# Optimization experiments

Measured on AMD Instinct MI355X. Metric: run time of the kernel, lower is better.

## Reference

```python
"""Two-layer interleaved hybrid decoder trunk (causal).

Layer 0 uses token mixer A (causal multi-scale pooling, PoolFormer style),
layer 1 uses token mixer B (MoBA block-sparse attention with learned block
choice, QK-norm and rotary). Every layer is a single pre-RMSNorm sub-layer whose
input projection also yields a SiLU gate path (Mamba-block style widening) that
multiplies the mixer output before the output projection.

Inputs:  x (BATCH, SEQ, D_MODEL) float32 plus per-layer weights.
Output:  (BATCH, SEQ, D_MODEL) float32 residual stream after DEPTH layers.
"""
import jax, jax.numpy as jnp
from jax import lax

D_MODEL = 1024
BATCH = 2
SEQ = 8192
DEPTH = 2

EXPAND = 2
D_INNER = EXPAND * D_MODEL
POOL_WINDOWS = (2, 4, 8, 16)
N_POOL_GROUPS = len(POOL_WINDOWS)
POOL_GROUP_DIM = D_INNER // N_POOL_GROUPS
HEAD_DIM = 128
N_HEADS = D_INNER // HEAD_DIM
MOBA_BLOCK = 256
MOBA_TOPK = 3
Q_CHUNK = 16
ROPE_THETA = 10000.0
EPS = 1e-6


def rms_norm(x, g):
    xf = x.astype(jnp.float32)
    y = xf * lax.rsqrt(jnp.mean(xf * xf, axis=-1, keepdims=True) + EPS)
    return (y * g.astype(jnp.float32)).astype(x.dtype)


def rope(x):
    S = x.shape[2]
    inv = ROPE_THETA ** (-jnp.arange(0, HEAD_DIM, 2, dtype=jnp.float32) / HEAD_DIM)
    ang = jnp.arange(S, dtype=jnp.float32)[:, None] * inv[None, :]
    cos, sin = jnp.cos(ang), jnp.sin(ang)
    xf = x.astype(jnp.float32)
    x1, x2 = xf[..., : HEAD_DIM // 2], xf[..., HEAD_DIM // 2:]
    out = jnp.concatenate([x1 * cos - x2 * sin, x2 * cos + x1 * sin], axis=-1)
    return out.astype(x.dtype)


def pool_mixer(u, w_pool, pool_scale):
    B, S, _ = u.shape
    uf = u.astype(jnp.float32).reshape(B, S, N_POOL_GROUPS, POOL_GROUP_DIM)
    cs = jnp.cumsum(uf, axis=1)
    pos = jnp.arange(1, S + 1, dtype=jnp.float32)
    outs = []
    for g, w in enumerate(POOL_WINDOWS):
        cg = cs[:, :, g]
        lag = jnp.pad(cg, ((0, 0), (w, 0), (0, 0)))[:, :S]
        cnt = jnp.minimum(pos, float(w))[None, :, None]
        outs.append((cg - lag) / cnt - uf[:, :, g])
    pooled = jnp.stack(outs, axis=2).astype(u.dtype)
    mixed = jnp.einsum('bsgc,gcd->bsgd', pooled, w_pool).reshape(B, S, D_INNER)
    return mixed * pool_scale


def pool_layer(x, norm_g, w_in, w_pool, pool_scale, w_out):
    h = rms_norm(x, norm_g)
    u, z = jnp.split(h @ w_in, 2, axis=-1)
    y = pool_mixer(u, w_pool, pool_scale) * jax.nn.silu(z)
    return x + y @ w_out


def moba_attention(q, k, v):
    B, H, S, dh = q.shape
    nb = -(-S // MOBA_BLOCK)
    pad = nb * MOBA_BLOCK - S
    kp = jnp.pad(k, ((0, 0), (0, 0), (0, pad), (0, 0)))
    vp = jnp.pad(v, ((0, 0), (0, 0), (0, pad), (0, 0)))
    kb = kp.reshape(B, H, nb, MOBA_BLOCK, dh)
    vb = vp.reshape(B, H, nb, MOBA_BLOCK, dh)
    k_mean = jnp.mean(kb.astype(jnp.float32), axis=3)

    q_blk = jnp.arange(S) // MOBA_BLOCK
    gate = jnp.einsum('bhsd,bhnd->bhsn', q.astype(jnp.float32), k_mean)
    past = jnp.arange(nb)[None, :] < q_blk[:, None]
    gate = jnp.where(past, gate, -jnp.inf)
    n_sel = min(MOBA_TOPK, nb)
    _, sel = lax.top_k(gate, n_sel)
    sel_valid = sel < q_blk[:, None]

    nc = S // Q_CHUNK

    def to_chunks(t):
        return jnp.moveaxis(t.reshape(B, H, nc, Q_CHUNK, *t.shape[3:]), 2, 0)

    scale = HEAD_DIM ** -0.5
    gather = jax.vmap(jax.vmap(lambda blocks, idx: blocks[idx]))

    def chunk_fn(args):
        c, qc, selc, validc = args
        start = c * Q_CHUNK
        own = start // MOBA_BLOCK
        k_own = lax.dynamic_slice_in_dim(kp, own * MOBA_BLOCK, MOBA_BLOCK, axis=2)
        v_own = lax.dynamic_slice_in_dim(vp, own * MOBA_BLOCK, MOBA_BLOCK, axis=2)
        q_pos = start + jnp.arange(Q_CHUNK)
        k_pos = own * MOBA_BLOCK + jnp.arange(MOBA_BLOCK)
        s_own = jnp.einsum('bhqd,bhkd->bhqk', qc, k_own).astype(jnp.float32) * scale
        s_own = jnp.where(k_pos[None, :] <= q_pos[:, None], s_own, -jnp.inf)
        k_sel = gather(kb, selc)
        v_sel = gather(vb, selc)
        s_sel = jnp.einsum('bhqd,bhqnkd->bhqnk', qc, k_sel).astype(jnp.float32) * scale
        s_sel = jnp.where(validc[..., None], s_sel, -jnp.inf)
        s = jnp.concatenate([s_own, s_sel.reshape(B, H, Q_CHUNK, n_sel * MOBA_BLOCK)], axis=-1)
        p = jax.nn.softmax(s, axis=-1).astype(v.dtype)
        p_own = p[..., :MOBA_BLOCK]
        p_sel = p[..., MOBA_BLOCK:].reshape(B, H, Q_CHUNK, n_sel, MOBA_BLOCK)
        return (jnp.einsum('bhqk,bhkd->bhqd', p_own, v_own)
                + jnp.einsum('bhqnk,bhqnkd->bhqd', p_sel, v_sel))

    out = lax.map(chunk_fn, (jnp.arange(nc), to_chunks(q), to_chunks(sel), to_chunks(sel_valid)))
    return jnp.moveaxis(out, 0, 2).reshape(B, H, S, dh)


def moba_layer(x, norm_g, w_in, q_norm, k_norm, w_out):
    B, S, _ = x.shape
    h = rms_norm(x, norm_g)
    q, k, v, z = jnp.split(h @ w_in, 4, axis=-1)

    def heads(t):
        return t.reshape(B, S, N_HEADS, HEAD_DIM).transpose(0, 2, 1, 3)

    q = rope(rms_norm(heads(q), q_norm))
    k = rope(rms_norm(heads(k), k_norm))
    v = heads(v)
    o = moba_attention(q, k, v).transpose(0, 2, 1, 3).reshape(B, S, D_INNER)
    return x + (o * jax.nn.silu(z)) @ w_out


def setup_inputs(seed: int = 0) -> dict:
    key = jax.random.key(seed)
    ks = jax.random.split(key, 12)
    f32 = jnp.float32
    nrm = jax.random.normal
    x = nrm(ks[0], (BATCH, SEQ, D_MODEL), f32)
    norm0 = 1.0 + 0.02 * nrm(ks[1], (D_MODEL,), f32)
    w_in0 = nrm(ks[2], (D_MODEL, 2 * D_INNER), f32) * D_MODEL ** -0.5
    w_pool0 = nrm(ks[3], (N_POOL_GROUPS, POOL_GROUP_DIM, POOL_GROUP_DIM), f32) * POOL_GROUP_DIM ** -0.5
    pool_scale0 = 1.0 + 0.02 * nrm(ks[4], (D_INNER,), f32)
    w_out0 = nrm(ks[5], (D_INNER, D_MODEL), f32) * D_INNER ** -0.5
    norm1 = 1.0 + 0.02 * nrm(ks[6], (D_MODEL,), f32)
    w_in1 = nrm(ks[7], (D_MODEL, 4 * D_INNER), f32) * D_MODEL ** -0.5
    q_norm1 = 1.0 + 0.02 * nrm(ks[8], (HEAD_DIM,), f32)
    k_norm1 = 1.0 + 0.02 * nrm(ks[9], (HEAD_DIM,), f32)
    w_out1 = nrm(ks[10], (D_INNER, D_MODEL), f32) * D_INNER ** -0.5
    return {"x": x,
            "norm0": norm0, "w_in0": w_in0, "w_pool0": w_pool0,
            "pool_scale0": pool_scale0, "w_out0": w_out0,
            "norm1": norm1, "w_in1": w_in1, "q_norm1": q_norm1,
            "k_norm1": k_norm1, "w_out1": w_out1}


def reference(x, norm0, w_in0, w_pool0, pool_scale0, w_out0,
              norm1, w_in1, q_norm1, k_norm1, w_out1):
    layers = (
        (pool_layer, (norm0, w_in0, w_pool0, pool_scale0, w_out0)),
        (moba_layer, (norm1, w_in1, q_norm1, k_norm1, w_out1)),
    )
    for i in range(DEPTH):
        layer_fn, params = layers[i]
        x = layer_fn(x, *params)
    return x
```

## Files before the change

### kernel.hip

```cpp
#include <hip/hip_runtime.h>
#include <hip/hip_cooperative_groups.h>
#include <cstdio>
#include <cstdint>
namespace cg = cooperative_groups;

#define LAS __attribute__((address_space(3)))
typedef unsigned short bf16_t;
typedef short bf16x8 __attribute__((ext_vector_type(8)));
typedef float f32x4 __attribute__((ext_vector_type(4)));
typedef float f32x2 __attribute__((ext_vector_type(2)));
typedef unsigned u32x4 __attribute__((ext_vector_type(4)));
typedef unsigned u32x2 __attribute__((ext_vector_type(2)));

constexpr int SEQ = 8192, NBATCH = 2, M = NBATCH * SEQ, D = 1024, DI = 2048, NH = 16, HD = 128, BLK = 256, NB = SEQ / BLK;
constexpr int NG = 4, HG = NH / NG, GW = HG * HD;
constexpr float EPS = 1e-6f;
constexpr float QSCALE = 0.08838834764831845f * 1.4426950408889634f;

constexpr size_t MiB = 1u << 20;
constexpr size_t WS_CTL = 0, CTL_BYTES = 65536;
constexpr size_t WS_BAR = 8192;
constexpr size_t WS_KMEAN = 1 * MiB;
constexpr size_t WS_SEL = 2 * MiB;
constexpr size_t WS_LPART = 3 * MiB;
// ... 285 lines not shown
    for (;;) {
        sum = 0u; cnt = 0u; mine = 0u;
#pragma unroll
        for (unsigned j = 0; j < 16; ++j) { const unsigned c = xb_ld(&bar[XB_XCNT(j)]); sum += c; cnt += (c > 0u) ? 1u : 0u; mine = (j == x) ? c : mine; }
        if (sum == G) break;
        __builtin_amdgcn_s_sleep(1);
        if ((++sp & 255u) == 0u) { if (xb_ld(&bar[XB_TMO])) break; if (sp > XB_SPIN_CAP) { atomicAdd(&bar[XB_TMO], 1u); break; } }
    }
    nloc = mine > 0u ? mine : 1u; nx = cnt > 0u ? cnt : 1u;
}
__device__ __forceinline__ void xcd_barrier(const XcdBarrier& b) {
    asm volatile("s_waitcnt vmcnt(0)" ::: "memory");
    __syncthreads();
    if (threadIdx.x == 0) {
        unsigned* bar = b.bar;
        __builtin_amdgcn_s_waitcnt(0);
        unsigned nloc = b.st[0], nx = b.st[1];
        if (nloc == 0u) { xcd_barrier_complete(bar, b.x, nloc, nx); b.st[0] = nloc; b.st[1] = nx; }
        const unsigned old = xb_add(&bar[XB_XSUB(b.x)], 1u);
        const unsigned gen = old / nloc;
        if (old + 1u == (gen + 1u) * nloc) {
            __builtin_amdgcn_fence(__ATOMIC_RELEASE, "agent");
            asm volatile("s_waitcnt vmcnt(0)" ::: "memory");
            const unsigned og = xb_add(&bar[XB_TOP], 1u);
            const unsigned tg = og / nx;
            if (og + 1u == (tg + 1u) * nx) xb_add(&bar[XB_TOPGEN], 1u);
            else XB_SPIN(xb_ld(&bar[XB_TOPGEN]) == tg, bar);
            __builtin_amdgcn_fence(__ATOMIC_ACQUIRE, "agent");
            xb_add(&bar[XB_XGEN(b.x)], 1u);
            asm volatile("s_waitcnt vmcnt(0)" ::: "memory");
        } else {
            XB_SPIN(xb_ld(&bar[XB_XGEN(b.x)]) == gen, bar);
            __builtin_amdgcn_fence(__ATOMIC_ACQUIRE, "agent");
            asm volatile("s_waitcnt vmcnt(0)" ::: "memory");
        }
    }
    __syncthreads();
}

struct Args { const float* in[11]; float* out; unsigned char* ws; int ph_lo, ph_hi, coop, pad; };

__device__ __forceinline__ void transpose_item(const float* W, int K, int N, bf16_t* WT, LAS float* scr, int item, int lane) {
    const int nblk = N / 32, kb = item / nblk, nb = item % nblk, k0 = 64 * kb, n0 = 32 * nb;
#pragma unroll 8
    for (int i = 0; i < 32; ++i) { const int kk = 2 * i + (lane >> 5); scr[kk * 33 + (lane & 31)] = W[(size_t)(k0 + kk) * N + n0 + (lane & 31)]; }
    asm volatile("s_waitcnt lgkmcnt(0)" ::: "memory");
    const int c = lane & 7;
#pragma unroll
    for (int j = 0; j < 4; ++j) { const int n = (lane >> 3) + 8 * j; const LAS float* s = scr + (8 * c) * 33 + n;
        u32x4 o; o.x = cvt_pk_bf16(s[0 * 33], s[1 * 33]); o.y = cvt_pk_bf16(s[2 * 33], s[3 * 33]); o.z = cvt_pk_bf16(s[4 * 33], s[5 * 33]); o.w = cvt_pk_bf16(s[6 * 33], s[7 * 33]);
        *(u32x4*)(WT + (size_t)(n0 + n) * K + k0 + 8 * c) = o; }
    asm volatile("s_waitcnt lgkmcnt(0)" ::: "memory");
}
__device__ __forceinline__ void rms_row(const float* xrow, const float* gain, bf16_t* orow, int lane) {
    const f32x4* xr = (const f32x4*)xrow + lane; const f32x4* gr = (const f32x4*)gain + lane;
    f32x4 v[4]; float s = 0.f;
#pragma unroll
    for (int j = 0; j < 4; ++j) { v[j] = xr[64 * j]; s += (v[j].x * v[j].x + v[j].y * v[j].y) + (v[j].z * v[j].z + v[j].w * v[j].w); }
    const float rstd = 1.0f / sqrtf(wave_sum(s) * (1.f / D) + EPS);
    u32x2* o8 = (u32x2*)orow + lane;
#pragma unroll
    for (int j = 0; j < 4; ++j) { const f32x4 gg = gr[64 * j]; u32x2 w; w.x = cvt_pk_bf16(v[j].x * rstd * gg.x, v[j].y * rstd * gg.y); w.y = cvt_pk_bf16(v[j].z * rstd * gg.z, v[j].w * rstd * gg.w); o8[64 * j] = w; }
}
__device__ __forceinline__ void rope_entry(int idx, f32x2* tab) {
    const int pos = idx >> 6, i = idx & 63;
    const float inv = (float)exp2(-(double)(2 * i) * (13.287712379549449 / 128.0));
    const float angf = (float)pos * inv;
    const double a = (double)angf; const double q = rint(a * 0.6366197723675814); const double r = a - q * 1.5707963267948966;
    const double r2 = r * r;
    double sn = r * (1.0 - r2 / 6.0 * (1.0 - r2 / 20.0 * (1.0 - r2 / 42.0 * (1.0 - r2 / 72.0 * (1.0 - r2 / 110.0 * (1.0 - r2 / 156.0))))));
    double cs = 1.0 - r2 / 2.0 * (1.0 - r2 / 12.0 * (1.0 - r2 / 30.0 * (1.0 - r2 / 56.0 * (1.0 - r2 / 90.0 * (1.0 - r2 / 132.0)))));
    const int qi = ((int)q) & 3;
    double c2, s2;
    if (qi == 0) { c2 = cs; s2 = sn; } else if (qi == 1) { c2 = -sn; s2 = cs; } else if (qi == 2) { c2 = -cs; s2 = -sn; } else { c2 = sn; s2 = -cs; }
    tab[idx] = (f32x2){(float)c2, (float)s2};
}

__global__ void __launch_bounds__(NTHREADS, 2) mega_fwd(Args args) {
    extern __shared__ __attribute__((aligned(16))) unsigned char lds_raw[];
    LAS unsigned char* lds = (LAS unsigned char*)lds_raw;
    cg::grid_group grid = cg::this_grid();
    const int G = gridDim.x, bx = blockIdx.x;
    volatile LAS unsigned* bst = (volatile LAS unsigned*)(lds + LDS_BYTES - 16);
    if (threadIdx.x < 4) bst[threadIdx.x] = 0u;
    __syncthreads();
    XcdBarrier xbar; xbar.bar = (unsigned*)(args.ws + WS_BAR); xbar.x = 0; xbar.st = bst;
    if (args.coop) xbar = xcd_barrier_post((unsigned*)(args.ws + WS_BAR), bst);
    unsigned char* ws = args.ws;
#define XIN (args.in[0])
#define norm0 (args.in[1])
#define w_in0 (args.in[2])
#define w_pool0 (args.in[3])
#define pool_scale0 (args.in[4])
#define w_out0 (args.in[5])
#define norm1 (args.in[6])
#define w_in1 (args.in[7])
#define q_norm1 (args.in[8])
#define k_norm1 (args.in[9])
#define w_out1 (args.in[10])
    float* out = args.out;
#define WIN0 ((bf16_t*)(ws + WS_WIN0))
#define WP ((bf16_t*)(ws + WS_WP))
#define WOUT0 ((bf16_t*)(ws + WS_WOUT0))
#define WIN1 ((bf16_t*)(ws + WS_WIN1))
#define WOUT1 ((bf16_t*)(ws + WS_WOUT1))
#define H0 ((bf16_t*)(ws + WS_H0))
#define POOLED ((bf16_t*)(ws + WS_POOLED))
#define U ((bf16_t*)(ws + WS_U))
#define SZ0 ((bf16_t*)(ws + WS_SZ0))
#define H1 ((bf16_t*)(ws + WS_H1))
#define QG ((bf16_t*)(ws + WS_QG))
#define KG ((bf16_t*)(ws + WS_KG))
#define VG ((bf16_t*)(ws + WS_VG))
#define SZG ((bf16_t*)(ws + WS_SZG))
#define OPART ((bf16_t*)(ws + WS_OPART))
#define AT ((bf16_t*)(ws + WS_A))
#define KMEAN ((float*)(ws + WS_KMEAN))
#define SEL ((unsigned*)(ws + WS_SEL))
#define LPART ((float*)(ws + WS_LPART))
#define TAB ((f32x2*)(ws + WS_TAB))
#define LIST ((unsigned short*)(ws + WS_LIST))
#define CNT ((unsigned*)(ws + WS_CTL))
    const int lo = args.ph_lo, hi = args.ph_hi;
#define IN(k) (lo <= (k) && (k) < hi)
#define SYNC(k) do { if (IN(k) && IN((k) + 1) && args.coop) { if (args.coop == 2) grid.sync(); else xcd_barrier(xbar); } } while (0)
    {
        if (IN(0) && (PH_MASK & 1)) {
            int tid = threadIdx.x; asm volatile("" : "+v"(tid)); const int lane = tid & 63, wave = __builtin_amdgcn_readfirstlane(tid >> 6); (void)lane; (void)wave;
            LAS float* scr = (LAS float*)(lds + wave * 16384);
            const int gw = bx * 8 + wave, NGW = G * 8;
            constexpr int I0 = (D / 64) * (2 * DI / 32), IP = (512 / 64) * (512 / 32), I1 = (DI / 64) * (D / 32), I2 = (D / 64) * (4 * DI / 32), I3 = I1;
            constexpr int NITEMS = I0 + 4 * IP + I1 + I2 + I3;
            for (int it = gw; it < NITEMS; it += NGW) {
                int r = it;
                if (r < I0) { transpose_item(w_in0, D, 2 * DI, WIN0, scr, r, lane); continue; } r -= I0;
                if (r < 4 * IP) { const int gp = r / IP; transpose_item(w_pool0 + (size_t)gp * 512 * 512, 512, 512, WP + (size_t)gp * 512 * 512, scr, r - gp * IP, lane); continue; } r -= 4 * IP;
                if (r < I1) { transpose_item(w_out0, DI, D, WOUT0, scr, r, lane); continue; } r -= I1;
                if (r < I2) { transpose_item(w_in1, D, 4 * DI, WIN1, scr, r, lane); continue; } r -= I2;
                transpose_item(w_out1, DI, D, WOUT1, scr, r, lane);
            }
            for (int idx = bx * NTHREADS + tid; idx < SEQ * 64; idx += G * NTHREADS) rope_entry(idx, TAB);
            for (int m = gw; m < M; m += NGW) rms_row(XIN + (size_t)m * D, norm0, H0 + (size_t)m * D, lane);
        }
        SYNC(0);
        if (IN(1) && (PH_MASK & 2)) {
            int tid = threadIdx.x; asm volatile("" : "+v"(tid)); const int lane = tid & 63, wave = __builtin_amdgcn_readfirstlane(tid >> 6); (void)lane; (void)wave;
            pg8::Gemm<D, D, D> g{H0, WIN0}; pg8::StaticOrder S; S.init(M, 2 * DI, G, bx);
            pg8::EpiSplit<DI, 8, 1> E{U, SZ0, U, U}; pg8::MapPlain<D, D> MP;
            pg8::gemm_phase(lds, g, S, MP, E);
        }
        SYNC(1);
        if (IN(2) && (PH_MASK & 4)) {
            int tid = threadIdx.x; asm volatile("" : "+v"(tid)); const int lane = tid & 63, wave = __builtin_amdgcn_readfirstlane(tid >> 6); (void)lane; (void)wave;
            const int cgp = tid & 255, hh = tid >> 8, col = cgp * 8, w = 2 << (cgp >> 6);
            for (int unit = bx; unit < M / 64; unit += G) {
                const int r0 = unit * 64 + hh * 32, p0 = r0 & (SEQ - 1);
                float sum[8];
#pragma unroll
                for (int e = 0; e < 8; ++e) sum[e] = 0.f;
                for (int i = 1; i < w; ++i) { if (p0 - i >= 0) { const u32x4 v = *(const u32x4*)(U + (size_t)(r0 - i) * DI + col);
                    sum[0] += bf_lo(v.x); sum[1] += bf_hi(v.x); sum[2] += bf_lo(v.y); sum[3] += bf_hi(v.y); sum[4] += bf_lo(v.z); sum[5] += bf_hi(v.z); sum[6] += bf_lo(v.w); sum[7] += bf_hi(v.w); } }
                for (int t = 0; t < 32; ++t) {
                    const int p = p0 + t; const u32x4 v = *(const u32x4*)(U + (size_t)(r0 + t) * DI + col);
                    float c[8] = {bf_lo(v.x), bf_hi(v.x), bf_lo(v.y), bf_hi(v.y), bf_lo(v.z), bf_hi(v.z), bf_lo(v.w), bf_hi(v.w)};
                    const float rc = 1.0f / (float)((p + 1) < w ? (p + 1) : w);
                    float o[8];
#pragma unroll
                    for (int e = 0; e < 8; ++e) { sum[e] += c[e]; o[e] = sum[e] * rc - c[e]; }
                    u32x4 wv; wv.x = cvt_pk_bf16(o[0], o[1]); wv.y = cvt_pk_bf16(o[2], o[3]); wv.z = cvt_pk_bf16(o[4], o[5]); wv.w = cvt_pk_bf16(o[6], o[7]);
                    *(u32x4*)(POOLED + (size_t)(r0 + t) * DI + col) = wv;
                    if (p - w + 1 >= 0) { const u32x4 q = *(const u32x4*)(U + (size_t)(r0 + t - w + 1) * DI + col);
                        sum[0] -= bf_lo(q.x); sum[1] -= bf_hi(q.x); sum[2] -= bf_lo(q.y); sum[3] -= bf_hi(q.y); sum[4] -= bf_lo(q.z); sum[5] -= bf_hi(q.z); sum[6] -= bf_lo(q.w); sum[7] -= bf_hi(q.w); }
                }
            }
        }
        SYNC(2);
        if (IN(3) && (PH_MASK & 8)) {
            int tid = threadIdx.x; asm volatile("" : "+v"(tid)); const int lane = tid & 63, wave = __builtin_amdgcn_readfirstlane(tid >> 6); (void)lane; (void)wave;
            pg8::Gemm<DI, 512, 512> g{POOLED, WP}; pg8::StaticOrder S; S.init(M, DI, G, bx);
            pg8::EpiGate E{U, SZ0, pool_scale0}; pg8::MapPool MP;
            pg8::gemm_phase(lds, g, S, MP, E);
        }
        SYNC(3);
        if (IN(4) && (PH_MASK & 16)) {
            int tid = threadIdx.x; asm volatile("" : "+v"(tid)); const int lane = tid & 63, wave = __builtin_amdgcn_readfirstlane(tid >> 6); (void)lane; (void)wave;
            pg8::Gemm<DI, DI, DI> g{U, WOUT0}; pg8::StaticOrder S; S.init(M, D, G, bx);
            pg8::EpiRes E{XIN, out}; pg8::MapPlain<DI, DI> MP;
            pg8::gemm_phase(lds, g, S, MP, E);
        }
        SYNC(4);
        if (IN(5) && (PH_MASK & 32)) {
            int tid = threadIdx.x; asm volatile("" : "+v"(tid)); const int lane = tid & 63, wave = __builtin_amdgcn_readfirstlane(tid >> 6); (void)lane; (void)wave;
            const int gw = bx * 8 + wave, NGW = G * 8;
            for (int m = gw; m < M; m += NGW) rms_row(out + (size_t)m * D, norm1, H1 + (size_t)m * D, lane);
        }
        SYNC(5);
#pragma unroll
        for (int g = 0; g < NG; ++g) {
            const int pb = 6 + 3 * g;
            if (IN(pb) && (PH_MASK & 64)) {
            int tid = threadIdx.x; asm volatile("" : "+v"(tid)); const int lane = tid & 63, wave = __builtin_amdgcn_readfirstlane(tid >> 6); (void)lane; (void)wave;
                if (g > 0) { const int gc = g - 1;
                for (int idx = bx * NTHREADS + tid; idx < M * HG * 16; idx += G * NTHREADS) {
                    const int pair = idx >> 4, ch = idx & 15, m = pair >> 2, hl = pair & 3;
                    const unsigned sel = SEL[(size_t)m * NH + gc * HG + hl];
                    float o[8]; float l = LPART[(size_t)pair * 4 + 3];
                    { const u32x4 v = *(const u32x4*)(OPART + ((size_t)pair * 4 + 3) * HD + ch * 8);
                      o[0] = bf_lo(v.x); o[1] = bf_hi(v.x); o[2] = bf_lo(v.y); o[3] = bf_hi(v.y); o[4] = bf_lo(v.z); o[5] = bf_hi(v.z); o[6] = bf_lo(v.w); o[7] = bf_hi(v.w); }
#pragma unroll
                    for (int e = 0; e < 3; ++e) if (((sel >> (8 * e)) & 0xffu) != 0xffu) {
                        const u32x4 v = *(const u32x4*)(OPART + ((size_t)pair * 4 + e) * HD + ch * 8); l += LPART[(size_t)pair * 4 + e];
                        o[0] += bf_lo(v.x); o[1] += bf_hi(v.x); o[2] += bf_lo(v.y); o[3] += bf_hi(v.y); o[4] += bf_lo(v.z); o[5] += bf_hi(v.z); o[6] += bf_lo(v.w); o[7] += bf_hi(v.w); }
                    const float rl = 1.0f / l;
                                        u32x4 w; w.x = cvt_pk_bf16(o[0] * rl, o[1] * rl); w.y = cvt_pk_bf16(o[2] * rl, o[3] * rl);
                    w.z = cvt_pk_bf16(o[4] * rl, o[5] * rl); w.w = cvt_pk_bf16(o[6] * rl, o[7] * rl);
                    *(u32x4*)(AT + (size_t)m * DI + gc * GW + hl * HD + ch * 8) = w;
                }
                }
                pg8::Gemm<D, D, D> gm{H1, WIN1}; pg8::StaticOrder S; S.init(M, 4 * GW, G, bx);
                pg8::EpiQkvz E{QG, KG, VG, SZG, q_norm1, k_norm1, TAB, KMEAN + (size_t)g * 8 * NB * HD, lds + 131072}; pg8::MapQkvz MP{g};
                pg8::gemm_phase(lds, gm, S, MP, E);
            }
            SYNC(pb);
            if (IN(pb + 1) && (PH_MASK & 256)) {
            int tid = threadIdx.x; asm volatile("" : "+v"(tid)); const int lane = tid & 63, wave = __builtin_amdgcn_readfirstlane(tid >> 6); (void)lane; (void)wave;
                LAS float* km = (LAS float*)lds;
                LAS float* mv = (LAS float*)(lds + 16384);
                LAS int* mi = (LAS int*)(lds + 16384 + 3072);
                LAS unsigned* lcnt = (LAS unsigned*)(lds + 16384 + 6144);
                LAS unsigned* lbase = lcnt + 32;
                if (tid < 32) lcnt[tid] = 0u;
                __syncthreads();
#pragma unroll 1
                for (int unit = bx; unit < 8 * NB; unit += G) {
                    const int bh = unit >> 5, qb = unit & 31, b = bh >> 2, hl = bh & 3;
                    const int qi = tid & 255, hf = tid >> 8;
                    const int s = qb * BLK + qi; const size_t mrow = (size_t)b * SEQ + s;
                    if (qb > 0) {
                        u32x4 qv[16];
#pragma unroll
                        for (int c = 0; c < 16; ++c) qv[c] = *(const u32x4*)(QG + mrow * GW + hl * HD + c * 8);
                        for (int c = tid; c < qb * 32; c += NTHREADS) *(LAS f32x4*)(km + c * 4) = *(const f32x4*)(KMEAN + (size_t)(g * 8 + bh) * NB * HD + c * 4);
                        __syncthreads();
                        float v0 = -INFINITY, v1 = -INFINITY, v2 = -INFINITY; int i0 = 255, i1 = 255, i2 = 255;
#pragma unroll 1
                        for (int n = hf; n < qb; n += 2) {
                            float acc = 0.f;
#pragma unroll
                            for (int c = 0; c < 16; ++c) { const f32x4 ka = *(const LAS f32x4*)(km + n * 128 + c * 8), kb = *(const LAS f32x4*)(km + n * 128 + c * 8 + 4);
                                acc += bf_lo(qv[c].x) * ka.x + bf_hi(qv[c].x) * ka.y + bf_lo(qv[c].y) * ka.z + bf_hi(qv[c].y) * ka.w + bf_lo(qv[c].z) * kb.x + bf_hi(qv[c].z) * kb.y + bf_lo(qv[c].w) * kb.z + bf_hi(qv[c].w) * kb.w; }
                            if (acc > v0) { v2 = v1; i2 = i1; v1 = v0; i1 = i0; v0 = acc; i0 = n; }
                            else if (acc > v1) { v2 = v1; i2 = i1; v1 = acc; i1 = n; }
                            else if (acc > v2) { v2 = acc; i2 = n; }
                        }
                        if (hf == 1) { mv[qi * 3] = v0; mv[qi * 3 + 1] = v1; mv[qi * 3 + 2] = v2; mi[qi * 3] = i0; mi[qi * 3 + 1] = i1; mi[qi * 3 + 2] = i2; }
                        __syncthreads();
                        unsigned rk0 = 0, rk1 = 0, rk2 = 0;
                        if (hf == 0) {
#pragma unroll
                            for (int e = 0; e < 3; ++e) { const float acc = mv[qi * 3 + e]; const int n = mi[qi * 3 + e];
                                if (n < 255) {
                                    const bool g0 = acc > v0 || (acc == v0 && n < i0), g1 = acc > v1 || (acc == v1 && n < i1), g2 = acc > v2 || (acc == v2 && n < i2);
                                    if (g0) { v2 = v1; i2 = i1; v1 = v0; i1 = i0; v0 = acc; i0 = n; }
                                    else if (g1) { v2 = v1; i2 = i1; v1 = acc; i1 = n; }
                                    else if (g2) { v2 = acc; i2 = n; }
                                } }
                            SEL[mrow * NH + g * HG + hl] = (unsigned)i0 | ((unsigned)i1 << 8) | ((unsigned)i2 << 16);
                            if (i0 < 255) rk0 = atomicAdd((unsigned*)&lcnt[i0], 1u);
                            if (i1 < 255) rk1 = atomicAdd((unsigned*)&lcnt[i1], 1u);
                            if (i2 < 255) rk2 = atomicAdd((unsigned*)&lcnt[i2], 1u);
                        }
                        __syncthreads();
                        if (tid < 32) { const unsigned c = lcnt[tid]; lbase[tid] = c ? atomicAdd(&CNT[g * 256 + bh * NB + tid], c) : 0u; lcnt[tid] = 0u; }
                        __syncthreads();
                        if (hf == 0) {
                            if (i0 < 255) LIST[(size_t)(bh * NB + i0) * SEQ + lbase[i0] + rk0] = (unsigned short)(s | (0 << 13));
                            if (i1 < 255) LIST[(size_t)(bh * NB + i1) * SEQ + lbase[i1] + rk1] = (unsigned short)(s | (1 << 13));
                            if (i2 < 255) LIST[(size_t)(bh * NB + i2) * SEQ + lbase[i2] + rk2] = (unsigned short)(s | (2 << 13));
                        }
                        __syncthreads();
                    } else if (hf == 0) {
                        SEL[mrow * NH + g * HG + hl] = 0x00ffffffu;
                    }
                }
            }
            SYNC(pb + 1);
            if (IN(pb + 2) && (PH_MASK & 512)) {
            int tid = threadIdx.x; asm volatile("" : "+v"(tid)); const int lane = tid & 63, wave = __builtin_amdgcn_readfirstlane(tid >> 6); (void)lane; (void)wave;
                LAS unsigned char* Ks = lds;
                LAS unsigned char* Vt = lds + 256 * 272;
                LAS int* pre = (LAS int*)(lds + 256 * 272 + 128 * 528);
                LAS float* red = (LAS float*)(lds + 256 * 272 + 128 * 528 + 2048);
                {
                    float mq = 0.f, mk = 0.f;
                    if (tid < 128) { mq = fabsf(q_norm1[tid]); mk = fabsf(k_norm1[tid]); }
#pragma unroll
                    for (int o = 1; o < 64; o <<= 1) { mq = fmaxf(mq, __shfl_xor(mq, o)); mk = fmaxf(mk, __shfl_xor(mk, o)); }
                    if (lane == 0) { red[wave * 2] = mq; red[wave * 2 + 1] = mk; }
                    if (tid < 256) pre[tid + 1] = 1 + (int)((CNT[g * 256 + tid] + 255u) >> 8);
                    if (tid == 0) pre[0] = 0;
                    __syncthreads();
                    if (tid == 0) { int a = 0; for (int i = 1; i <= 256; ++i) { a += pre[i]; pre[i] = a; } }
                    __syncthreads();
                }
                const float MSH = 128.0f * QSCALE * fmaxf(red[0], red[2]) * fmaxf(red[1], red[3]) * 1.02f;
                const int total = pre[256];
                const int fr = lane & 15, fq = lane >> 4;
                const int istart = (int)(((long)total * bx) / G), iend = (int)(((long)total * (bx + 1)) / G);
                int cur_li = -1;
#pragma unroll 1
                for (int item = istart; item < iend; ++item) {
                    int loi = 0, hii = 256;
                    while (hii - loi > 1) { const int mid = (loi + hii) >> 1; if (pre[mid] <= item) loi = mid; else hii = mid; }
                    const int li = loi, c = item - pre[li], bh = li >> 5, n = li & 31, b = bh >> 2, hl = bh & 3;
                    const int cnt = (int)CNT[g * 256 + li];
                    const size_t rowbase = (size_t)b * SEQ;
                    const bool restage = (li != cur_li); cur_li = li;
                    if (restage) {
                    __syncthreads();
                    for (int cc = tid; cc < 256 * 16; cc += NTHREADS) { const int r = cc >> 4, c16 = cc & 15;
                        *(LAS u32x4*)(Ks + r * 272 + c16 * 16) = *(const u32x4*)(KG + (rowbase + n * BLK + r) * GW + hl * HD + c16 * 8); }
                    for (int task = tid; task < 1024; task += NTHREADS) {
                        const int a = (task & 15) | ((task >> 5) & 3) << 4, cch = ((task >> 4) & 1) | ((task >> 7) << 1);
                        u32x4 v[4];
#pragma unroll
                        for (int kk = 0; kk < 4; ++kk) v[kk] = *(const u32x4*)(VG + (rowbase + n * BLK + a * 4 + kk) * GW + hl * HD + cch * 8);
#pragma unroll
                        for (int e = 0; e < 4; ++e) {
                            const unsigned w0 = e == 0 ? v[0].x : e == 1 ? v[0].y : e == 2 ? v[0].z : v[0].w, w1 = e == 0 ? v[1].x : e == 1 ? v[1].y : e == 2 ? v[1].z : v[1].w;
                            const unsigned w2 = e == 0 ? v[2].x : e == 1 ? v[2].y : e == 2 ? v[2].z : v[2].w, w3 = e == 0 ? v[3].x : e == 1 ? v[3].y : e == 2 ? v[3].z : v[3].w;
                            u32x2 lo2, hi2;
                            lo2.x = (w0 & 0xffffu) | (w1 << 16); lo2.y = (w2 & 0xffffu) | (w3 << 16);
                            hi2.x = (w0 >> 16) | (w1 & 0xffff0000u); hi2.y = (w2 >> 16) | (w3 & 0xffff0000u);
                            *(LAS u32x2*)(Vt + (cch * 8 + 2 * e) * 528 + a * 8) = lo2;
                            *(LAS u32x2*)(Vt + (cch * 8 + 2 * e + 1) * 528 + a * 8) = hi2;
                        }
                    }
// ... 50 lines not shown
#pragma unroll
                            for (int t = 0; t < 2; ++t) {
                                float p[8];
#pragma unroll
                                for (int kt = 0; kt < 2; ++kt)
#pragma unroll
                                    for (int j = 0; j < 4; ++j) { float pv = __builtin_amdgcn_exp2f(sacc[kt][t][j]);
                                        const int key = kg * 32 + kt * 16 + fq * 4 + j; if (key > (t == 0 ? qrel0 : qrel1)) pv = 0.f;
                                        p[kt * 4 + j] = pv; }
                                u32x4 w; w.x = cvt_pk_bf16(p[0], p[1]); w.y = cvt_pk_bf16(p[2], p[3]); w.z = cvt_pk_bf16(p[4], p[5]); w.w = cvt_pk_bf16(p[6], p[7]);
                                pb[t] = __builtin_bit_cast(bf16x8, w);
                            }
                        } else {
#pragma unroll
                            for (int t = 0; t < 2; ++t) {
                                u32x4 w;
                                w.x = cvt_pk_bf16(__builtin_amdgcn_exp2f(sacc[0][t][0]), __builtin_amdgcn_exp2f(sacc[0][t][1])); w.y = cvt_pk_bf16(__builtin_amdgcn_exp2f(sacc[0][t][2]), __builtin_amdgcn_exp2f(sacc[0][t][3]));
                                w.z = cvt_pk_bf16(__builtin_amdgcn_exp2f(sacc[1][t][0]), __builtin_amdgcn_exp2f(sacc[1][t][1])); w.w = cvt_pk_bf16(__builtin_amdgcn_exp2f(sacc[1][t][2]), __builtin_amdgcn_exp2f(sacc[1][t][3]));
                                pb[t] = __builtin_bit_cast(bf16x8, w);
                            }
                        }
                        __builtin_amdgcn_sched_barrier(0);
                        lacc[0] = __builtin_amdgcn_mfma_f32_16x16x32_bf16(ones, pb[0], lacc[0], 0, 0, 0);
                        lacc[1] = __builtin_amdgcn_mfma_f32_16x16x32_bf16(ones, pb[1], lacc[1], 0, 0, 0);
#pragma unroll
                        for (int dt = 0; dt < 8; ++dt) {
                            u32x4 vv; vv.x = va[dt].x; vv.y = va[dt].y; vv.z = vb[dt].x; vv.w = vb[dt].y; const bf16x8 vf = __builtin_bit_cast(bf16x8, vv);
                            oacc[0][dt] = __builtin_amdgcn_mfma_f32_16x16x32_bf16(vf, pb[0], oacc[0][dt], 0, 0, 0);
                            oacc[1][dt] = __builtin_amdgcn_mfma_f32_16x16x32_bf16(vf, pb[1], oacc[1][dt], 0, 0, 0);
                        }
                    }
#pragma unroll
                    for (int t = 0; t < 2; ++t) {
                        const float l = lacc[t][0];
                        if (qok[t]) {
                            const size_t pair = (rowbase + qpos[t]) * HG + hl;
                            bf16_t* op = OPART + (pair * 4 + qslot[t]) * HD + fq * 4;
                            const bf16_t* zp = SZG + (rowbase + qpos[t]) * GW + hl * HD + fq * 4;
                            u32x2 zz[8];
#pragma unroll
                            for (int dt = 0; dt < 8; ++dt) zz[dt] = *(const u32x2*)(zp + dt * 16);
#pragma unroll
                            for (int dt = 0; dt < 8; ++dt) { u32x2 w; w.x = cvt_pk_bf16(oacc[t][dt][0] * bf_lo(zz[dt].x), oacc[t][dt][1] * bf_hi(zz[dt].x)); w.y = cvt_pk_bf16(oacc[t][dt][2] * bf_lo(zz[dt].y), oacc[t][dt][3] * bf_hi(zz[dt].y)); *(u32x2*)(op + dt * 16) = w; }
                            if (fq == 0) LPART[pair * 4 + qslot[t]] = l;
                        }
                    }
                }
            }
            SYNC(pb + 2);
        }
        if (IN(6 + 3 * NG) && (PH_MASK & 1024)) {
            int tid = threadIdx.x; asm volatile("" : "+v"(tid)); const int lane = tid & 63, wave = __builtin_amdgcn_readfirstlane(tid >> 6); (void)lane; (void)wave;
            { const int gc = NG - 1;
                for (int idx = bx * NTHREADS + tid; idx < M * HG * 16; idx += G * NTHREADS) {
                    const int pair = idx >> 4, ch = idx & 15, m = pair >> 2, hl = pair & 3;
                    const unsigned sel = SEL[(size_t)m * NH + gc * HG + hl];
                    float o[8]; float l = LPART[(size_t)pair * 4 + 3];
                    { const u32x4 v = *(const u32x4*)(OPART + ((size_t)pair * 4 + 3) * HD + ch * 8);
                      o[0] = bf_lo(v.x); o[1] = bf_hi(v.x); o[2] = bf_lo(v.y); o[3] = bf_hi(v.y); o[4] = bf_lo(v.z); o[5] = bf_hi(v.z); o[6] = bf_lo(v.w); o[7] = bf_hi(v.w); }
#pragma unroll
                    for (int e = 0; e < 3; ++e) if (((sel >> (8 * e)) & 0xffu) != 0xffu) {
                        const u32x4 v = *(const u32x4*)(OPART + ((size_t)pair * 4 + e) * HD + ch * 8); l += LPART[(size_t)pair * 4 + e];
                        o[0] += bf_lo(v.x); o[1] += bf_hi(v.x); o[2] += bf_lo(v.y); o[3] += bf_hi(v.y); o[4] += bf_lo(v.z); o[5] += bf_hi(v.z); o[6] += bf_lo(v.w); o[7] += bf_hi(v.w); }
                    const float rl = 1.0f / l;
                                        u32x4 w; w.x = cvt_pk_bf16(o[0] * rl, o[1] * rl); w.y = cvt_pk_bf16(o[2] * rl, o[3] * rl);
                    w.z = cvt_pk_bf16(o[4] * rl, o[5] * rl); w.w = cvt_pk_bf16(o[6] * rl, o[7] * rl);
                    *(u32x4*)(AT + (size_t)m * DI + gc * GW + hl * HD + ch * 8) = w;
                }
            }
        }
        SYNC(6 + 3 * NG);
        if (IN(7 + 3 * NG) && (PH_MASK & 2048)) {
            int tid = threadIdx.x; asm volatile("" : "+v"(tid)); const int lane = tid & 63, wave = __builtin_amdgcn_readfirstlane(tid >> 6); (void)lane; (void)wave;
            pg8::Gemm<DI, DI, DI> gm{AT, WOUT1}; pg8::StaticOrder S; S.init(M, D, G, bx);
            pg8::EpiRes E{out, out}; pg8::MapPlain<DI, DI> MP;
            pg8::gemm_phase(lds, gm, S, MP, E);
        }
    }
}

constexpr int NPHASES = 6 + 3 * NG + 2;

extern "C" void kernel_launch(void* const* d_in, const int* in_sizes, int n_in, void* d_out, int out_size, void* d_ws, size_t ws_size, hipStream_t stream) {
    static int grid = 0;
    if (grid == 0) {
        int dev = 0, cus = 0, per_cu = 0;
        hipGetDevice(&dev);
        hipDeviceGetAttribute(&cus, hipDeviceAttributeMultiprocessorCount, dev);
        hipFuncSetAttribute((const void*)mega_fwd, hipFuncAttributeMaxDynamicSharedMemorySize, LDS_BYTES);
        hipOccupancyMaxActiveBlocksPerMultiprocessor(&per_cu, (const void*)mega_fwd, NTHREADS, LDS_BYTES);
        if (per_cu < 1) { fprintf(stderr, "kernel_launch: occupancy query says %d blocks per CU\n", per_cu); per_cu = 1; }
        grid = cus;
        if (ws_size < WS_END) fprintf(stderr, "kernel_launch: workspace too small: %zu < %zu\n", ws_size, (size_t)WS_END);
    }
    hipMemsetAsync((char*)d_ws + WS_CTL, 0, CTL_BYTES, stream);
    Args a{};
    for (int i = 0; i < 11; ++i) a.in[i] = (const float*)d_in[i];
    a.out = (float*)d_out; a.ws = (unsigned char*)d_ws; a.pad = 0;
#if defined(MK_PER_PHASE)
    for (int ph = 0; ph < NPHASES; ++ph) { a.ph_lo = ph; a.ph_hi = ph + 1; a.coop = 0; hipLaunchKernelGGL(mega_fwd, dim3(grid), dim3(NTHREADS), LDS_BYTES, stream, a); }
#else
    a.ph_lo = 0; a.ph_hi = NPHASES; a.coop = 1;
    void* kargs[] = {&a};
    hipError_t e = hipLaunchCooperativeKernel((const void*)mega_fwd, dim3(grid), dim3(NTHREADS), kargs, LDS_BYTES, stream);
    if (e != hipSuccess) fprintf(stderr, "cooperative launch failed: %s (grid %d)\n", hipGetErrorString(e), grid);
#endif
}
```

Before: 1.263 ms.

## Batch RMSNorm rows, prefetch pooling loads, branchless combine, MFMA block selection

```diff
diff --git a/kernel.hip b/kernel.hip
--- a/kernel.hip
+++ b/kernel.hip
@@ -361,15 +361,24 @@
         *(u32x4*)(WT + (size_t)(n0 + n) * K + k0 + 8 * c) = o; }
     asm volatile("s_waitcnt lgkmcnt(0)" ::: "memory");
 }
-__device__ __forceinline__ void rms_row(const float* xrow, const float* gain, bf16_t* orow, int lane) {
-    const f32x4* xr = (const f32x4*)xrow + lane; const f32x4* gr = (const f32x4*)gain + lane;
-    f32x4 v[4]; float s = 0.f;
-#pragma unroll
-    for (int j = 0; j < 4; ++j) { v[j] = xr[64 * j]; s += (v[j].x * v[j].x + v[j].y * v[j].y) + (v[j].z * v[j].z + v[j].w * v[j].w); }
-    const float rstd = 1.0f / sqrtf(wave_sum(s) * (1.f / D) + EPS);
-    u32x2* o8 = (u32x2*)orow + lane;
-#pragma unroll
-    for (int j = 0; j < 4; ++j) { const f32x4 gg = gr[64 * j]; u32x2 w; w.x = cvt_pk_bf16(v[j].x * rstd * gg.x, v[j].y * rstd * gg.y); w.y = cvt_pk_bf16(v[j].z * rstd * gg.z, v[j].w * rstd * gg.w); o8[64 * j] = w; }
+template <int NR>
+__device__ __forceinline__ void rms_rows(const float* xbase, const float* gain, bf16_t* obase, int m, int stride, int lane) {
+    f32x4 v[NR][4]; float s[NR];
+#pragma unroll
+    for (int r = 0; r < NR; ++r) { const f32x4* xr = (const f32x4*)(xbase + (size_t)(m + r * stride) * D) + lane;
+#pragma unroll
+        for (int j = 0; j < 4; ++j) v[r][j] = xr[64 * j]; }
+#pragma unroll
+    for (int r = 0; r < NR; ++r) { float a = 0.f;
+#pragma unroll
+        for (int j = 0; j < 4; ++j) a += (v[r][j].x * v[r][j].x + v[r][j].y * v[r][j].y) + (v[r][j].z * v[r][j].z + v[r][j].w * v[r][j].w);
+        s[r] = 1.0f / sqrtf(wave_sum(a) * (1.f / D) + EPS); }
+    const f32x4* gr = (const f32x4*)gain + lane;
+#pragma unroll
+    for (int j = 0; j < 4; ++j) { const f32x4 gg = gr[64 * j];
+#pragma unroll
+        for (int r = 0; r < NR; ++r) { u32x2 w; w.x = cvt_pk_bf16(v[r][j].x * s[r] * gg.x, v[r][j].y * s[r] * gg.y); w.y = cvt_pk_bf16(v[r][j].z * s[r] * gg.z, v[r][j].w * s[r] * gg.w);
+            ((u32x2*)(obase + (size_t)(m + r * stride) * D) + lane)[64 * j] = w; } }
 }
 __device__ __forceinline__ void rope_entry(int idx, f32x2* tab) {
     const int pos = idx >> 6, i = idx & 63;
@@ -449,7 +458,7 @@
                 transpose_item(w_out1, DI, D, WOUT1, scr, r, lane);
             }
             for (int idx = bx * NTHREADS + tid; idx < SEQ * 64; idx += G * NTHREADS) rope_entry(idx, TAB);
-            for (int m = gw; m < M; m += NGW) rms_row(XIN + (size_t)m * D, norm0, H0 + (size_t)m * D, lane);
+            for (int m = gw; m < M; m += 4 * NGW) { if (m + 3 * NGW < M) rms_rows<4>(XIN, norm0, H0, m, NGW, lane); else for (int r = 0; r < 4; ++r) if (m + r * NGW < M) rms_rows<1>(XIN, norm0, H0, m + r * NGW, 0, lane); }
         }
         SYNC(0);
         if (IN(1) && (PH_MASK & 2)) {
@@ -469,17 +478,26 @@
                 for (int e = 0; e < 8; ++e) sum[e] = 0.f;
                 for (int i = 1; i < w; ++i) { if (p0 - i >= 0) { const u32x4 v = *(const u32x4*)(U + (size_t)(r0 - i) * DI + col);
                     sum[0] += bf_lo(v.x); sum[1] += bf_hi(v.x); sum[2] += bf_lo(v.y); sum[3] += bf_hi(v.y); sum[4] += bf_lo(v.z); sum[5] += bf_hi(v.z); sum[6] += bf_lo(v.w); sum[7] += bf_hi(v.w); } }
-                for (int t = 0; t < 32; ++t) {
-                    const int p = p0 + t; const u32x4 v = *(const u32x4*)(U + (size_t)(r0 + t) * DI + col);
-                    float c[8] = {bf_lo(v.x), bf_hi(v.x), bf_lo(v.y), bf_hi(v.y), bf_lo(v.z), bf_hi(v.z), bf_lo(v.w), bf_hi(v.w)};
-                    const float rc = 1.0f / (float)((p + 1) < w ? (p + 1) : w);
-                    float o[8];
-#pragma unroll
-                    for (int e = 0; e < 8; ++e) { sum[e] += c[e]; o[e] = sum[e] * rc - c[e]; }
-                    u32x4 wv; wv.x = cvt_pk_bf16(o[0], o[1]); wv.y = cvt_pk_bf16(o[2], o[3]); wv.z = cvt_pk_bf16(o[4], o[5]); wv.w = cvt_pk_bf16(o[6], o[7]);
-                    *(u32x4*)(POOLED + (size_t)(r0 + t) * DI + col) = wv;
-                    if (p - w + 1 >= 0) { const u32x4 q = *(const u32x4*)(U + (size_t)(r0 + t - w + 1) * DI + col);
-                        sum[0] -= bf_lo(q.x); sum[1] -= bf_hi(q.x); sum[2] -= bf_lo(q.y); sum[3] -= bf_hi(q.y); sum[4] -= bf_lo(q.z); sum[5] -= bf_hi(q.z); sum[6] -= bf_lo(q.w); sum[7] -= bf_hi(q.w); }
+#pragma unroll 1
+                for (int tb = 0; tb < 32; tb += 8) {
+                    u32x4 nw[8], tr[8];
+#pragma unroll
+                    for (int t = 0; t < 8; ++t) nw[t] = *(const u32x4*)(U + (size_t)(r0 + tb + t) * DI + col);
+#pragma unroll
+                    for (int t = 0; t < 8; ++t) { const int pl = p0 + tb + t - w + 1; tr[t] = (u32x4){0u, 0u, 0u, 0u}; if (pl >= 0) tr[t] = *(const u32x4*)(U + (size_t)(r0 + tb + t - w + 1) * DI + col); }
+#pragma unroll
+                    for (int t = 0; t < 8; ++t) {
+                        const int p = p0 + tb + t; const u32x4 v = nw[t];
+                        float c[8] = {bf_lo(v.x), bf_hi(v.x), bf_lo(v.y), bf_hi(v.y), bf_lo(v.z), bf_hi(v.z), bf_lo(v.w), bf_hi(v.w)};
+                        const float rc = 1.0f / (float)((p + 1) < w ? (p + 1) : w);
+                        float o[8];
+#pragma unroll
+                        for (int e = 0; e < 8; ++e) { sum[e] += c[e]; o[e] = sum[e] * rc - c[e]; }
+                        u32x4 wv; wv.x = cvt_pk_bf16(o[0], o[1]); wv.y = cvt_pk_bf16(o[2], o[3]); wv.z = cvt_pk_bf16(o[4], o[5]); wv.w = cvt_pk_bf16(o[6], o[7]);
+                        *(u32x4*)(POOLED + (size_t)(r0 + tb + t) * DI + col) = wv;
+                        const u32x4 q = tr[t];
+                        sum[0] -= bf_lo(q.x); sum[1] -= bf_hi(q.x); sum[2] -= bf_lo(q.y); sum[3] -= bf_hi(q.y); sum[4] -= bf_lo(q.z); sum[5] -= bf_hi(q.z); sum[6] -= bf_lo(q.w); sum[7] -= bf_hi(q.w);
+                    }
                 }
             }
         }
@@ -501,7 +519,7 @@
         if (IN(5) && (PH_MASK & 32)) {
             int tid = threadIdx.x; asm volatile("" : "+v"(tid)); const int lane = tid & 63, wave = __builtin_amdgcn_readfirstlane(tid >> 6); (void)lane; (void)wave;
             const int gw = bx * 8 + wave, NGW = G * 8;
-            for (int m = gw; m < M; m += NGW) rms_row(out + (size_t)m * D, norm1, H1 + (size_t)m * D, lane);
+            for (int m = gw; m < M; m += 4 * NGW) { if (m + 3 * NGW < M) rms_rows<4>(out, norm1, H1, m, NGW, lane); else for (int r = 0; r < 4; ++r) if (m + r * NGW < M) rms_rows<1>(out, norm1, H1, m + r * NGW, 0, lane); }
         }
         SYNC(5);
 #pragma unroll
@@ -510,18 +528,23 @@
             if (IN(pb) && (PH_MASK & 64)) {
             int tid = threadIdx.x; asm volatile("" : "+v"(tid)); const int lane = tid & 63, wave = __builtin_amdgcn_readfirstlane(tid >> 6); (void)lane; (void)wave;
                 if (g > 0) { const int gc = g - 1;
+#pragma unroll 2
                 for (int idx = bx * NTHREADS + tid; idx < M * HG * 16; idx += G * NTHREADS) {
                     const int pair = idx >> 4, ch = idx & 15, m = pair >> 2, hl = pair & 3;
                     const unsigned sel = SEL[(size_t)m * NH + gc * HG + hl];
-                    float o[8]; float l = LPART[(size_t)pair * 4 + 3];
-                    { const u32x4 v = *(const u32x4*)(OPART + ((size_t)pair * 4 + 3) * HD + ch * 8);
-                      o[0] = bf_lo(v.x); o[1] = bf_hi(v.x); o[2] = bf_lo(v.y); o[3] = bf_hi(v.y); o[4] = bf_lo(v.z); o[5] = bf_hi(v.z); o[6] = bf_lo(v.w); o[7] = bf_hi(v.w); }
-#pragma unroll
-                    for (int e = 0; e < 3; ++e) if (((sel >> (8 * e)) & 0xffu) != 0xffu) {
-                        const u32x4 v = *(const u32x4*)(OPART + ((size_t)pair * 4 + e) * HD + ch * 8); l += LPART[(size_t)pair * 4 + e];
-                        o[0] += bf_lo(v.x); o[1] += bf_hi(v.x); o[2] += bf_lo(v.y); o[3] += bf_hi(v.y); o[4] += bf_lo(v.z); o[5] += bf_hi(v.z); o[6] += bf_lo(v.w); o[7] += bf_hi(v.w); }
+                    const f32x4 lp = *(const f32x4*)(LPART + (size_t)pair * 4);
+                    u32x4 pv[4];
+#pragma unroll
+                    for (int e = 0; e < 4; ++e) pv[e] = *(const u32x4*)(OPART + ((size_t)pair * 4 + e) * HD + ch * 8);
+                    float o[8]; float l = lp.w;
+                    o[0] = bf_lo(pv[3].x); o[1] = bf_hi(pv[3].x); o[2] = bf_lo(pv[3].y); o[3] = bf_hi(pv[3].y); o[4] = bf_lo(pv[3].z); o[5] = bf_hi(pv[3].z); o[6] = bf_lo(pv[3].w); o[7] = bf_hi(pv[3].w);
+#pragma unroll
+                    for (int e = 0; e < 3; ++e) { const bool ok = ((sel >> (8 * e)) & 0xffu) != 0xffu; const u32x4 v = pv[e];
+                        l += ok ? lp[e] : 0.f;
+                        o[0] += ok ? bf_lo(v.x) : 0.f; o[1] += ok ? bf_hi(v.x) : 0.f; o[2] += ok ? bf_lo(v.y) : 0.f; o[3] += ok ? bf_hi(v.y) : 0.f;
+                        o[4] += ok ? bf_lo(v.z) : 0.f; o[5] += ok ? bf_hi(v.z) : 0.f; o[6] += ok ? bf_lo(v.w) : 0.f; o[7] += ok ? bf_hi(v.w) : 0.f; }
                     const float rl = 1.0f / l;
-                                        u32x4 w; w.x = cvt_pk_bf16(o[0] * rl, o[1] * rl); w.y = cvt_pk_bf16(o[2] * rl, o[3] * rl);
+                    u32x4 w; w.x = cvt_pk_bf16(o[0] * rl, o[1] * rl); w.y = cvt_pk_bf16(o[2] * rl, o[3] * rl);
                     w.z = cvt_pk_bf16(o[4] * rl, o[5] * rl); w.w = cvt_pk_bf16(o[6] * rl, o[7] * rl);
                     *(u32x4*)(AT + (size_t)m * DI + gc * GW + hl * HD + ch * 8) = w;
                 }
@@ -533,47 +556,60 @@
             SYNC(pb);
             if (IN(pb + 1) && (PH_MASK & 256)) {
             int tid = threadIdx.x; asm volatile("" : "+v"(tid)); const int lane = tid & 63, wave = __builtin_amdgcn_readfirstlane(tid >> 6); (void)lane; (void)wave;
-                LAS float* km = (LAS float*)lds;
-                LAS float* mv = (LAS float*)(lds + 16384);
-                LAS int* mi = (LAS int*)(lds + 16384 + 3072);
-                LAS unsigned* lcnt = (LAS unsigned*)(lds + 16384 + 6144);
+                LAS unsigned char* kmh = lds;
+                LAS unsigned char* kml = lds + 32 * 272;
+                LAS unsigned* lcnt = (LAS unsigned*)(lds + 2 * 32 * 272);
                 LAS unsigned* lbase = lcnt + 32;
                 if (tid < 32) lcnt[tid] = 0u;
                 __syncthreads();
+                const int fr = lane & 15, fq = lane >> 4;
+#define TOP3_INS(val, idx) do { const float v_ = (val); const int n_ = (idx); \
+        if (v_ > v0 || (v_ == v0 && n_ < i0)) { v2 = v1; i2 = i1; v1 = v0; i1 = i0; v0 = v_; i0 = n_; } \
+        else if (v_ > v1 || (v_ == v1 && n_ < i1)) { v2 = v1; i2 = i1; v1 = v_; i1 = n_; } \
+        else if (v_ > v2 || (v_ == v2 && n_ < i2)) { v2 = v_; i2 = n_; } } while (0)
 #pragma unroll 1
                 for (int unit = bx; unit < 8 * NB; unit += G) {
                     const int bh = unit >> 5, qb = unit & 31, b = bh >> 2, hl = bh & 3;
-                    const int qi = tid & 255, hf = tid >> 8;
-                    const int s = qb * BLK + qi; const size_t mrow = (size_t)b * SEQ + s;
                     if (qb > 0) {
-                        u32x4 qv[16];
-#pragma unroll
-                        for (int c = 0; c < 16; ++c) qv[c] = *(const u32x4*)(QG + mrow * GW + hl * HD + c * 8);
-                        for (int c = tid; c < qb * 32; c += NTHREADS) *(LAS f32x4*)(km + c * 4) = *(const f32x4*)(KMEAN + (size_t)(g * 8 + bh) * NB * HD + c * 4);
+                        for (int idx = tid; idx < qb * 32; idx += NTHREADS) { const int n = idx >> 5, c4 = idx & 31;
+                            const f32x4 v = *(const f32x4*)(KMEAN + ((size_t)(g * 8 + bh) * NB + n) * HD + c4 * 4);
+                            u32x2 h; h.x = cvt_pk_bf16(v.x, v.y); h.y = cvt_pk_bf16(v.z, v.w);
+                            u32x2 l; l.x = cvt_pk_bf16(v.x - bf_lo(h.x), v.y - bf_hi(h.x)); l.y = cvt_pk_bf16(v.z - bf_lo(h.y), v.w - bf_hi(h.y));
+                            *(LAS u32x2*)(kmh + n * 272 + c4 * 8) = h; *(LAS u32x2*)(kml + n * 272 + c4 * 8) = l; }
+                        bf16x8 qf[2][4];
+#pragma unroll
+                        for (int t = 0; t < 2; ++t) { const bf16_t* qp = QG + ((size_t)b * SEQ + qb * BLK + wave * 32 + t * 16 + fr) * GW + hl * HD + fq * 8;
+#pragma unroll
+                            for (int ks = 0; ks < 4; ++ks) qf[t][ks] = *(const bf16x8*)(qp + ks * 32); }
                         __syncthreads();
-                        float v0 = -INFINITY, v1 = -INFINITY, v2 = -INFINITY; int i0 = 255, i1 = 255, i2 = 255;
-#pragma unroll 1
-                        for (int n = hf; n < qb; n += 2) {
-                            float acc = 0.f;
-#pragma unroll
-                            for (int c = 0; c < 16; ++c) { const f32x4 ka = *(const LAS f32x4*)(km + n * 128 + c * 8), kb = *(const LAS f32x4*)(km + n * 128 + c * 8 + 4);
-                                acc += bf_lo(qv[c].x) * ka.x + bf_hi(qv[c].x) * ka.y + bf_lo(qv[c].y) * ka.z + bf_hi(qv[c].y) * ka.w + bf_lo(qv[c].z) * kb.x + bf_hi(qv[c].z) * kb.y + bf_lo(qv[c].w) * kb.z + bf_hi(qv[c].w) * kb.w; }
-                            if (acc > v0) { v2 = v1; i2 = i1; v1 = v0; i1 = i0; v0 = acc; i0 = n; }
-                            else if (acc > v1) { v2 = v1; i2 = i1; v1 = acc; i1 = n; }
-                            else if (acc > v2) { v2 = acc; i2 = n; }
+                        f32x4 sacc[2][2];
+#pragma unroll
+                        for (int nt = 0; nt < 2; ++nt) { sacc[nt][0] = (f32x4){0.f, 0.f, 0.f, 0.f}; sacc[nt][1] = (f32x4){0.f, 0.f, 0.f, 0.f}; }
+#pragma unroll
+                        for (int nt = 0; nt < 2; ++nt) if (nt * 16 < qb) {
+#pragma unroll
+                            for (int ks = 0; ks < 4; ++ks) { const bf16x8 ah = *(const LAS bf16x8*)(kmh + (nt * 16 + fr) * 272 + ks * 64 + fq * 16), al = *(const LAS bf16x8*)(kml + (nt * 16 + fr) * 272 + ks * 64 + fq * 16);
+#pragma unroll
+                                for (int t = 0; t < 2; ++t) { sacc[nt][t] = __builtin_amdgcn_mfma_f32_16x16x32_bf16(ah, qf[t][ks], sacc[nt][t], 0, 0, 0); sacc[nt][t] = __builtin_amdgcn_mfma_f32_16x16x32_bf16(al, qf[t][ks], sacc[nt][t], 0, 0, 0); } } }
+                        float tv[2][3]; int ti[2][3];
+#pragma unroll
+                        for (int t = 0; t < 2; ++t) {
+                            float v0 = -INFINITY, v1 = -INFINITY, v2 = -INFINITY; int i0 = 255, i1 = 255, i2 = 255;
+#pragma unroll
+                            for (int nt = 0; nt < 2; ++nt)
+#pragma unroll
+                                for (int j = 0; j < 4; ++j) { const int n = nt * 16 + fq * 4 + j; if (n < qb) TOP3_INS(sacc[nt][t][j], n); }
+#pragma unroll
+                            for (int st = 16; st <= 32; st <<= 1) {
+                                const float a0 = __shfl_xor(v0, st), a1 = __shfl_xor(v1, st), a2 = __shfl_xor(v2, st); const int b0 = __shfl_xor(i0, st), b1 = __shfl_xor(i1, st), b2 = __shfl_xor(i2, st);
+                                if (b0 < 255) TOP3_INS(a0, b0); if (b1 < 255) TOP3_INS(a1, b1); if (b2 < 255) TOP3_INS(a2, b2);
+                            }
+                            tv[t][0] = v0; tv[t][1] = v1; tv[t][2] = v2; ti[t][0] = i0; ti[t][1] = i1; ti[t][2] = i2;
                         }
-                        if (hf == 1) { mv[qi * 3] = v0; mv[qi * 3 + 1] = v1; mv[qi * 3 + 2] = v2; mi[qi * 3] = i0; mi[qi * 3 + 1] = i1; mi[qi * 3 + 2] = i2; }
-                        __syncthreads();
+                        const int i0 = fq == 0 ? ti[0][0] : ti[1][0], i1 = fq == 0 ? ti[0][1] : ti[1][1], i2 = fq == 0 ? ti[0][2] : ti[1][2];
+                        const int s = qb * BLK + wave * 32 + lane; const size_t mrow = (size_t)b * SEQ + s;
                         unsigned rk0 = 0, rk1 = 0, rk2 = 0;
-                        if (hf == 0) {
-#pragma unroll
-                            for (int e = 0; e < 3; ++e) { const float acc = mv[qi * 3 + e]; const int n = mi[qi * 3 + e];
-                                if (n < 255) {
-                                    const bool g0 = acc > v0 || (acc == v0 && n < i0), g1 = acc > v1 || (acc == v1 && n < i1), g2 = acc > v2 || (acc == v2 && n < i2);
-                                    if (g0) { v2 = v1; i2 = i1; v1 = v0; i1 = i0; v0 = acc; i0 = n; }
-                                    else if (g1) { v2 = v1; i2 = i1; v1 = acc; i1 = n; }
-                                    else if (g2) { v2 = acc; i2 = n; }
-                                } }
+                        if (lane < 32) {
                             SEL[mrow * NH + g * HG + hl] = (unsigned)i0 | ((unsigned)i1 << 8) | ((unsigned)i2 << 16);
                             if (i0 < 255) rk0 = atomicAdd((unsigned*)&lcnt[i0], 1u);
                             if (i1 < 255) rk1 = atomicAdd((unsigned*)&lcnt[i1], 1u);
@@ -582,16 +618,17 @@
                         __syncthreads();
                         if (tid < 32) { const unsigned c = lcnt[tid]; lbase[tid] = c ? atomicAdd(&CNT[g * 256 + bh * NB + tid], c) : 0u; lcnt[tid] = 0u; }
                         __syncthreads();
-                        if (hf == 0) {
+                        if (lane < 32) {
                             if (i0 < 255) LIST[(size_t)(bh * NB + i0) * SEQ + lbase[i0] + rk0] = (unsigned short)(s | (0 << 13));
                             if (i1 < 255) LIST[(size_t)(bh * NB + i1) * SEQ + lbase[i1] + rk1] = (unsigned short)(s | (1 << 13));
                             if (i2 < 255) LIST[(size_t)(bh * NB + i2) * SEQ + lbase[i2] + rk2] = (unsigned short)(s | (2 << 13));
                         }
                         __syncthreads();
-                    } else if (hf == 0) {
-                        SEL[mrow * NH + g * HG + hl] = 0x00ffffffu;
+                    } else if (tid < 256) {
+                        SEL[((size_t)b * SEQ + tid) * NH + g * HG + hl] = 0x00ffffffu;
                     }
                 }
+#undef TOP3_INS
             }
             SYNC(pb + 1);
             if (IN(pb + 2) && (PH_MASK & 512)) {
@@ -748,18 +785,23 @@
         if (IN(6 + 3 * NG) && (PH_MASK & 1024)) {
             int tid = threadIdx.x; asm volatile("" : "+v"(tid)); const int lane = tid & 63, wave = __builtin_amdgcn_readfirstlane(tid >> 6); (void)lane; (void)wave;
             { const int gc = NG - 1;
+#pragma unroll 2
                 for (int idx = bx * NTHREADS + tid; idx < M * HG * 16; idx += G * NTHREADS) {
                     const int pair = idx >> 4, ch = idx & 15, m = pair >> 2, hl = pair & 3;
                     const unsigned sel = SEL[(size_t)m * NH + gc * HG + hl];
-                    float o[8]; float l = LPART[(size_t)pair * 4 + 3];
-                    { const u32x4 v = *(const u32x4*)(OPART + ((size_t)pair * 4 + 3) * HD + ch * 8);
-                      o[0] = bf_lo(v.x); o[1] = bf_hi(v.x); o[2] = bf_lo(v.y); o[3] = bf_hi(v.y); o[4] = bf_lo(v.z); o[5] = bf_hi(v.z); o[6] = bf_lo(v.w); o[7] = bf_hi(v.w); }
-#pragma unroll
-                    for (int e = 0; e < 3; ++e) if (((sel >> (8 * e)) & 0xffu) != 0xffu) {
-                        const u32x4 v = *(const u32x4*)(OPART + ((size_t)pair * 4 + e) * HD + ch * 8); l += LPART[(size_t)pair * 4 + e];
-                        o[0] += bf_lo(v.x); o[1] += bf_hi(v.x); o[2] += bf_lo(v.y); o[3] += bf_hi(v.y); o[4] += bf_lo(v.z); o[5] += bf_hi(v.z); o[6] += bf_lo(v.w); o[7] += bf_hi(v.w); }
+                    const f32x4 lp = *(const f32x4*)(LPART + (size_t)pair * 4);
+                    u32x4 pv[4];
+#pragma unroll
+                    for (int e = 0; e < 4; ++e) pv[e] = *(const u32x4*)(OPART + ((size_t)pair * 4 + e) * HD + ch * 8);
+                    float o[8]; float l = lp.w;
+                    o[0] = bf_lo(pv[3].x); o[1] = bf_hi(pv[3].x); o[2] = bf_lo(pv[3].y); o[3] = bf_hi(pv[3].y); o[4] = bf_lo(pv[3].z); o[5] = bf_hi(pv[3].z); o[6] = bf_lo(pv[3].w); o[7] = bf_hi(pv[3].w);
+#pragma unroll
+                    for (int e = 0; e < 3; ++e) { const bool ok = ((sel >> (8 * e)) & 0xffu) != 0xffu; const u32x4 v = pv[e];
+                        l += ok ? lp[e] : 0.f;
+                        o[0] += ok ? bf_lo(v.x) : 0.f; o[1] += ok ? bf_hi(v.x) : 0.f; o[2] += ok ? bf_lo(v.y) : 0.f; o[3] += ok ? bf_hi(v.y) : 0.f;
+                        o[4] += ok ? bf_lo(v.z) : 0.f; o[5] += ok ? bf_hi(v.z) : 0.f; o[6] += ok ? bf_lo(v.w) : 0.f; o[7] += ok ? bf_hi(v.w) : 0.f; }
                     const float rl = 1.0f / l;
-                                        u32x4 w; w.x = cvt_pk_bf16(o[0] * rl, o[1] * rl); w.y = cvt_pk_bf16(o[2] * rl, o[3] * rl);
+                    u32x4 w; w.x = cvt_pk_bf16(o[0] * rl, o[1] * rl); w.y = cvt_pk_bf16(o[2] * rl, o[3] * rl);
                     w.z = cvt_pk_bf16(o[4] * rl, o[5] * rl); w.w = cvt_pk_bf16(o[6] * rl, o[7] * rl);
                     *(u32x4*)(AT + (size_t)m * DI + gc * GW + hl * HD + ch * 8) = w;
                 }
```

Result: faster. 1.196 ms (-5.2%).
